# Kernel optimization log

Measured on AMD Instinct MI355X. Metric: run time of the kernel, lower is better.

## Reference

```python
import math
import jax, jax.numpy as jnp
from jax import lax
import numpy as np

D_MODEL = 1024
BATCH = 1
SEQ = 16384
DEPTH = 1
DEC_BATCH = 16
DEC_SEQ = 16
PAST_LEN = 2048

CHUNK = 64
Q_BLOCK = 128
HEAD_DIM = 64
N_DIFF_HEADS = 4
N_FOX_HEADS = 8
A_WIDTH = N_DIFF_HEADS * 2 * HEAD_DIM
B_WIDTH = N_FOX_HEADS * HEAD_DIM
D_FF = ((8 * D_MODEL // 3 + 255) // 256) * 256
NUM_BUCKETS = 32
MAX_DISTANCE = 128
ALPHA = (2 * DEPTH) ** 0.25
BETA = (8 * DEPTH) ** -0.25
FORGET_BIAS = 3.0
LN_EPS = 1e-5
NEG = -1e30
IN_COLS = 3 * A_WIDTH + 3 * B_WIDTH + N_FOX_HEADS + 2 * D_MODEL
SPLITS = [int(v) for v in np.cumsum([A_WIDTH] * 3 + [B_WIDTH] * 3 + [N_FOX_HEADS])]


def layer_norm(x, g, b):
    x32 = x.astype(jnp.float32)
    mu = jnp.mean(x32, axis=-1, keepdims=True)
    var = jnp.mean(jnp.square(x32 - mu), axis=-1, keepdims=True)
    return ((x32 - mu) * lax.rsqrt(var + LN_EPS) * g + b).astype(x.dtype)


def modulation(c, w, b):
    m = jax.nn.silu(c) @ w + b
    return [t[:, None, :] for t in jnp.split(m, 6, axis=-1)]


def t5_bucket(rel):
    nb = NUM_BUCKETS // 2
    ret = jnp.where(rel > 0, nb, 0)
    n = jnp.abs(rel)
    max_exact = nb // 2
    nf = jnp.maximum(n, 1).astype(jnp.float32)
    large = max_exact + (jnp.log(nf / max_exact) / math.log(MAX_DISTANCE / max_exact)
                         * (nb - max_exact)).astype(jnp.int32)
    large = jnp.minimum(large, nb - 1)
    return ret + jnp.where(n < max_exact, n, large)


def mixer_inputs(h, w_in_l, b_forget_l):
    B, T, _ = h.shape
    z = h @ w_in_l
    qa, ka, va, qb, kb, vb, f_logit, gates = jnp.split(z, SPLITS, axis=-1)
    heads_a = lambda a: a.reshape(B, T, N_DIFF_HEADS, 2 * HEAD_DIM)
    heads_b = lambda a: a.reshape(B, T, N_FOX_HEADS, HEAD_DIM)
    logf = jax.nn.log_sigmoid((f_logit + b_forget_l).astype(jnp.float32))
    ga, gb = jnp.split(gates, 2, axis=-1)
    return (heads_a(qa), heads_a(ka), heads_a(va), heads_b(qb), heads_b(kb), heads_b(vb), logf, ga, gb)


def diff_attention(qa, ka, va, q_pos, k_pos, rel_bias, lam):
    mask = (k_pos[None, :] // CHUNK) <= (q_pos[:, None] // CHUNK)
    bias = jnp.transpose(rel_bias[t5_bucket(k_pos[None, :] - q_pos[:, None])], (2, 0, 1)).astype(jnp.float32)
    scale = HEAD_DIM ** -0.5

    def probs(q, k):
        s = jnp.einsum('bqhd,bkhd->bhqk', q, k).astype(jnp.float32) * scale + bias
        return jax.nn.softmax(jnp.where(mask, s, NEG), axis=-1)

    p = probs(qa[..., :HEAD_DIM], ka[..., :HEAD_DIM]) - lam * probs(qa[..., HEAD_DIM:], ka[..., HEAD_DIM:])
    return jnp.einsum('bhqk,bkhe->bqhe', p.astype(va.dtype), va)


def fox_attention(q, k, v, fq, fk, q_pos, k_pos):
    mask = k_pos[None, :] <= q_pos[:, None]
    decay = jnp.transpose(fq, (0, 2, 1))[..., :, None] - jnp.transpose(fk, (0, 2, 1))[..., None, :]
    s = jnp.einsum('bqhd,bkhd->bhqk', q, k).astype(jnp.float32) * (HEAD_DIM ** -0.5) + decay
    p = jax.nn.softmax(jnp.where(mask, s, NEG), axis=-1)
    return jnp.einsum('bhqk,bkhd->bqhd', p.astype(v.dtype), v)


def prompt_attention(qa, ka, va, qb, kb, vb, F, rel_bias, lam):
    B, S = qa.shape[:2]
    k_pos = jnp.arange(S, dtype=jnp.int32)

    def block(i):
        start = i * Q_BLOCK
        sl = lambda a: lax.dynamic_slice_in_dim(a, start, Q_BLOCK, axis=1)
        q_pos = start + jnp.arange(Q_BLOCK, dtype=jnp.int32)
        oa = diff_attention(sl(qa), ka, va, q_pos, k_pos, rel_bias, lam)
        ob = fox_attention(sl(qb), kb, vb, sl(F), F, q_pos, k_pos)
        return oa, ob

    oa, ob = lax.map(block, jnp.arange(S // Q_BLOCK, dtype=jnp.int32))
    unblock = lambda o: jnp.moveaxis(o, 0, 1).reshape(B, S, o.shape[3], o.shape[4])
    return unblock(oa), unblock(ob)


def mixer_output(oa, ob, ga, gb, subln_g_l, w_a, w_b, w_o_l, lam_init):
    B, T = oa.shape[:2]
    oa32 = oa.astype(jnp.float32)
    oa = (oa32 * lax.rsqrt(jnp.mean(jnp.square(oa32), axis=-1, keepdims=True) + LN_EPS)
          * subln_g_l * (1.0 - lam_init)).astype(ob.dtype)
    pa = oa.reshape(B, T, A_WIDTH) @ w_a
    pb = ob.reshape(B, T, B_WIDTH) @ w_b
    return (jax.nn.sigmoid(ga) * pa + jax.nn.sigmoid(gb) * pb) @ w_o_l


def post_mixer(x, y_mix, mod, ln1_g_l, ln1_b_l, ln2_g_l, ln2_b_l, w_ffn_in_l, w_ffn_out_l):
    _, _, gate1, shift2, scale2, gate2 = mod
    x1 = layer_norm(ALPHA * x + gate1 * y_mix, ln1_g_l, ln1_b_l)
    h2 = x1 * (1 + scale2) + shift2
    g, u = jnp.split(h2 @ w_ffn_in_l, 2, axis=-1)
    f = (jax.nn.silu(g) * u) @ w_ffn_out_l
    return layer_norm(ALPHA * x1 + gate2 * f, ln2_g_l, ln2_b_l)


def setup_inputs(seed: int = 0) -> dict:
    key = jax.random.key(seed)
    ks = jax.random.split(key, 32)
    nrm = lambda k, shape, s=1.0: jax.random.normal(k, shape, jnp.float32) * s
    col_scale = jnp.concatenate([
        jnp.ones((2 * A_WIDTH,), jnp.float32), jnp.full((A_WIDTH,), BETA, jnp.float32),
        jnp.ones((2 * B_WIDTH,), jnp.float32), jnp.full((B_WIDTH,), BETA, jnp.float32),
        jnp.ones((N_FOX_HEADS + 2 * D_MODEL,), jnp.float32)])
    return {
        'x_prompt': nrm(ks[0], (BATCH, SEQ, D_MODEL)),
        'x_sample': nrm(ks[1], (DEC_BATCH, DEC_SEQ, D_MODEL)),
        'cache_diff_k': nrm(ks[2], (DEPTH, DEC_BATCH, PAST_LEN, N_DIFF_HEADS, 2 * HEAD_DIM)),
        'cache_diff_v': nrm(ks[3], (DEPTH, DEC_BATCH, PAST_LEN, N_DIFF_HEADS, 2 * HEAD_DIM), BETA),
        'cache_fox_k': nrm(ks[4], (DEPTH, DEC_BATCH, PAST_LEN, N_FOX_HEADS, HEAD_DIM)),
        'cache_fox_v': nrm(ks[5], (DEPTH, DEC_BATCH, PAST_LEN, N_FOX_HEADS, HEAD_DIM), BETA),
        'cache_fox_logf': jax.nn.log_sigmoid(FORGET_BIAS + nrm(ks[6], (DEPTH, DEC_BATCH, PAST_LEN, N_FOX_HEADS))),
        'c_prompt': nrm(ks[7], (BATCH, D_MODEL)),
        'c_sample': nrm(ks[8], (DEC_BATCH, D_MODEL)),
        'w_ada': nrm(ks[9], (DEPTH, D_MODEL, 6 * D_MODEL), D_MODEL ** -0.5),
        'b_ada': nrm(ks[10], (DEPTH, 6 * D_MODEL), 0.02),
        'w_in': nrm(ks[11], (DEPTH, D_MODEL, IN_COLS), D_MODEL ** -0.5) * col_scale,
        'b_forget': FORGET_BIAS + nrm(ks[12], (DEPTH, N_FOX_HEADS), 0.1),
        'lambda_q1': nrm(ks[13], (DEPTH, HEAD_DIM), 0.1),
        'lambda_k1': nrm(ks[14], (DEPTH, HEAD_DIM), 0.1),
        'lambda_q2': nrm(ks[15], (DEPTH, HEAD_DIM), 0.1),
        'lambda_k2': nrm(ks[16], (DEPTH, HEAD_DIM), 0.1),
        'subln_g': 1.0 + nrm(ks[17], (DEPTH, 2 * HEAD_DIM), 0.02),
        'rel_bias': nrm(ks[18], (NUM_BUCKETS, N_DIFF_HEADS), 0.5),
        'w_branch_a': nrm(ks[19], (DEPTH, A_WIDTH, D_MODEL), A_WIDTH ** -0.5 * BETA),
        'w_branch_b': nrm(ks[20], (DEPTH, B_WIDTH, D_MODEL), B_WIDTH ** -0.5 * BETA),
        'w_o': nrm(ks[21], (DEPTH, D_MODEL, D_MODEL), D_MODEL ** -0.5 * BETA),
        'ln1_g': 1.0 + nrm(ks[22], (DEPTH, D_MODEL), 0.02),
        'ln1_b': nrm(ks[23], (DEPTH, D_MODEL), 0.02),
        'ln2_g': 1.0 + nrm(ks[24], (DEPTH, D_MODEL), 0.02),
        'ln2_b': nrm(ks[25], (DEPTH, D_MODEL), 0.02),
        'w_ffn_in': nrm(ks[26], (DEPTH, D_MODEL, 2 * D_FF), D_MODEL ** -0.5 * BETA),
        'w_ffn_out': nrm(ks[27], (DEPTH, D_FF, D_MODEL), D_FF ** -0.5 * BETA),
    }


def reference(x_prompt, x_sample, cache_diff_k, cache_diff_v, cache_fox_k, cache_fox_v, cache_fox_logf,
              c_prompt, c_sample, w_ada, b_ada, w_in, b_forget, lambda_q1, lambda_k1, lambda_q2, lambda_k2,
              subln_g, rel_bias, w_branch_a, w_branch_b, w_o, ln1_g, ln1_b, ln2_g, ln2_b, w_ffn_in, w_ffn_out):
    f32 = jnp.float32
    xp, xs = x_prompt, x_sample
    past = cache_diff_k.shape[2]
    dk_p, dv_p, fk_p, fv_p, fl_p = [], [], [], [], []
    dk_s, dv_s, fk_s, fv_s, fl_s = [], [], [], [], []
    for l in range(DEPTH):
        lam_init = 0.8 - 0.6 * math.exp(-0.3 * l)
        lam = (jnp.exp(jnp.sum(lambda_q1[l].astype(f32) * lambda_k1[l].astype(f32)))
               - jnp.exp(jnp.sum(lambda_q2[l].astype(f32) * lambda_k2[l].astype(f32))) + lam_init)
        ffn_w = (ln1_g[l], ln1_b[l], ln2_g[l], ln2_b[l], w_ffn_in[l], w_ffn_out[l])

        mod_p = modulation(c_prompt, w_ada[l], b_ada[l])
        hp = xp * (1 + mod_p[1]) + mod_p[0]
        qa, ka, va, qb, kb, vb, logf, ga, gb = mixer_inputs(hp, w_in[l], b_forget[l])
        F = jnp.cumsum(logf, axis=1)
        oa, ob = prompt_attention(qa, ka, va, qb, kb, vb, F, rel_bias, lam)
        y_mix = mixer_output(oa, ob, ga, gb, subln_g[l], w_branch_a[l], w_branch_b[l], w_o[l], lam_init)
        xp_next = post_mixer(xp, y_mix, mod_p, *ffn_w)
        dk_p.append(ka); dv_p.append(va); fk_p.append(kb); fv_p.append(vb); fl_p.append(logf.astype(xp.dtype))

        mod_s = modulation(c_sample, w_ada[l], b_ada[l])
        hs = xs * (1 + mod_s[1]) + mod_s[0]
        qa_s, ka_s, va_s, qb_s, kb_s, vb_s, logf_s, ga_s, gb_s = mixer_inputs(hs, w_in[l], b_forget[l])
        T = xs.shape[1]
        k_pos = jnp.arange(past + T, dtype=jnp.int32)
        q_pos = past + jnp.arange(T, dtype=jnp.int32)
        ka_all = jnp.concatenate([cache_diff_k[l], ka_s], axis=1)
        va_all = jnp.concatenate([cache_diff_v[l], va_s], axis=1)
        kb_all = jnp.concatenate([cache_fox_k[l], kb_s], axis=1)
        vb_all = jnp.concatenate([cache_fox_v[l], vb_s], axis=1)
        F_all = jnp.cumsum(jnp.concatenate([cache_fox_logf[l].astype(f32), logf_s], axis=1), axis=1)
        oa_s = diff_attention(qa_s, ka_all, va_all, q_pos, k_pos, rel_bias, lam)
        ob_s = fox_attention(qb_s, kb_all, vb_all, F_all[:, past:], F_all, q_pos, k_pos)
        y_mix_s = mixer_output(oa_s, ob_s, ga_s, gb_s, subln_g[l], w_branch_a[l], w_branch_b[l], w_o[l], lam_init)
        xs_next = post_mixer(xs, y_mix_s, mod_s, *ffn_w)
        dk_s.append(ka_s); dv_s.append(va_s); fk_s.append(kb_s); fv_s.append(vb_s); fl_s.append(logf_s.astype(xs.dtype))

        xp, xs = xp_next, xs_next

    st = lambda lst: jnp.stack(lst, axis=0)
    return (xp, xs, st(dk_p), st(dv_p), st(fk_p), st(fv_p), st(fl_p),
            st(dk_s), st(dv_s), st(fk_s), st(fv_s), st(fl_s))
```

## Files before the change

kernel.hip:

```cpp
#include <hip/hip_runtime.h>
#include <hip/hip_cooperative_groups.h>
#include <cstdint>
#include <cstdio>
namespace cg = cooperative_groups;

#ifndef PROBE_DUP
#define PROBE_DUP -1
#endif
#ifndef PROBE_PV
#define PROBE_PV 0
#endif
#ifndef PROBE_MASK
#define PROBE_MASK 7
#endif
#ifndef MK_N_LAUNCHES
#define MK_N_LAUNCHES 1
#endif

#define LAS __attribute__((address_space(3)))
typedef unsigned short bf16_t;
typedef short bf16x8 __attribute__((ext_vector_type(8)));
typedef short s16x4 __attribute__((ext_vector_type(4)));
typedef float f32x4 __attribute__((ext_vector_type(4)));
typedef float f32x2 __attribute__((ext_vector_type(2)));
typedef float f32x16 __attribute__((ext_vector_type(16)));
typedef unsigned u32x4 __attribute__((ext_vector_type(4)));
typedef unsigned u32x2 __attribute__((ext_vector_type(2)));

constexpr int DM = 1024, SEQ = 16384, DEC_B = 16, DEC_T = 16, NSMP = DEC_B * DEC_T, MT = SEQ + NSMP, PAST = 2048, SKV = PAST + DEC_T;
constexpr int NZ = 5120, DFF = 2816, NFF2 = 2 * DFF, WIN_COLS = 5128;
constexpr float LOG2E = 1.4426950408889634f, C2 = 0.125f * LOG2E, ALPHA = 1.189207115002721f, LN_EPS = 1e-5f;
constexpr int NPH = 11;

constexpr size_t O_Y = 0, O_DKP = (size_t)MT * DM, O_DVP = O_DKP + (size_t)SEQ * 512, O_FKP = O_DVP + (size_t)SEQ * 512, O_FVP = O_FKP + (size_t)SEQ * 512,
                 O_FLP = O_FVP + (size_t)SEQ * 512, O_DKS = O_FLP + (size_t)SEQ * 8, O_DVS = O_DKS + (size_t)NSMP * 512, O_FKS = O_DVS + (size_t)NSMP * 512,
                 O_FVS = O_FKS + (size_t)NSMP * 512, O_FLS = O_FVS + (size_t)NSMP * 512, O_END = O_FLS + (size_t)NSMP * 8;

constexpr size_t MiB = 1u << 20;
constexpr size_t WS_CTL = 0, CTL_BYTES = 64 * 1024;
constexpr size_t WS_MOD = 1 * MiB;
constexpr size_t WS_FP = 2 * MiB;
constexpr size_t WS_FS = 3 * MiB;
constexpr size_t WS_WIN = 8 * MiB;
constexpr size_t WS_WAB = 18 * MiB;
constexpr size_t WS_WO2 = 20 * MiB;
constexpr size_t WS_WFI = 24 * MiB;
constexpr size_t WS_WFO = 35 * MiB;
constexpr size_t WS_XN = 48 * MiB;
constexpr size_t WS_QA = 84 * MiB, WS_KA = 101 * MiB, WS_VA = 118 * MiB, WS_QB = 135 * MiB, WS_KB = 152 * MiB, WS_VB = 169 * MiB;
constexpr size_t WS_ACT = 84 * MiB;
constexpr size_t WS_G = 188 * MiB;
constexpr size_t WS_AB = 254 * MiB;
constexpr size_t WS_OD1 = WS_XN, WS_OD2 = 288 * MiB;
constexpr size_t WS_PF = 304 * MiB, WS_PD = 309 * MiB;
constexpr size_t WS_TB = WS_AB;
constexpr size_t WS_X1B = WS_G;
constexpr size_t WS_SLAB = 288 * MiB;
constexpr size_t WS_ZSL = 320 * MiB;
constexpr size_t WS_END = 342 * MiB;

constexpr int LDS_BYTES = 147456;

struct Args { const float* in[28]; float* out; unsigned char* ws; int ph_lo, ph_hi; };

__device__ __forceinline__ int lane_id_opaque() { int l = (int)__builtin_amdgcn_mbcnt_hi(~0u, __builtin_amdgcn_mbcnt_lo(~0u, 0u)); asm volatile("" : "+v"(l)); return l; }
__device__ __forceinline__ unsigned f2bf(float f) { unsigned u = __builtin_bit_cast(unsigned, f); return (u + 0x7fffu + ((u >> 16) & 1u)) >> 16; }
__device__ __forceinline__ unsigned pk2(float lo, float hi) { return f2bf(lo) | (f2bf(hi) << 16); }
__device__ __forceinline__ float bf2f(unsigned short b) { return __builtin_bit_cast(float, (unsigned)b << 16); }
__device__ __forceinline__ float bflo(unsigned w) { return __builtin_bit_cast(float, w << 16); }
__device__ __forceinline__ float bfhi(unsigned w) { return __builtin_bit_cast(float, w & 0xffff0000u); }
__device__ __forceinline__ float wave_sum(float v) {
#pragma unroll
    for (int o = 1; o < 64; o <<= 1) v += __shfl_xor(v, o);
    return v;
}
__device__ __forceinline__ float sigmoidf_(float x) { return 1.0f / (1.0f + __expf(-x)); }
__device__ __forceinline__ float siluf_(float x) { return x / (1.0f + __expf(-x)); }

namespace pg8 {
constexpr int BM = 256, BK = 64, HALF = 128, HTB = HALF * BK * 2, STAGE_BYTES = 8 * HTB, NXCD = 8, WGM = 8;
__host__ __device__ __forceinline__ int lds_byte(int r, int c) { const int st = (r >> 4) * 2 + (c >> 5), rr = r & 15, cc = c & 31, ob = rr * 64 + cc * 2; return st * 1024 + (ob ^ (((ob >> 9) & 1) << 5)); }
__host__ __device__ __forceinline__ void stage_rc(int b, int& R, int& C) { const int st = b / 1024, sb = b % 1024, swz = sb ^ (((sb >> 9) & 1) << 5); R = (st >> 1) * 16 + swz / 64; C = (st & 1) * 32 + (swz % 64) / 2; }
__host__ __device__ __forceinline__ int perm32(int rho) { const int n = rho >> 4, i = rho & 15; return 8 * (i >> 2) + 4 * n + (i & 3); }

struct Unit { int pm, pn, ks; };
struct Gemm { const bf16_t* A; const bf16_t* Bt; int lda, ldb, K, a_split_pn, a_split_off, kpart; };

struct StaticOrder {
    int nM, nN, nwg, G, c, pm0;
    __device__ void init(int nM_, int nN_, int G_, int c_, int pm0_) { nM = nM_; nN = nN_; nwg = nM * nN; G = G_; c = c_; pm0 = pm0_; }
    __device__ bool next(int i, Unit& u) const {
        const long L = (long)i * G + c; if (L >= nwg) return false;
// ... 196 lines not shown
        asm volatile("" : "+v"(fr), "+v"(fq));
        const int row0 = u.pm * 256 + wr * 64 + fr, c0 = u.pn * 256 + wc * 32 + 8 * fq;
#pragma unroll
        for (int ai = 0; ai < 2; ++ai)
#pragma unroll
            for (int m = 0; m < 4; ++m) { const size_t ro = (size_t)(row0 + ai * 128 + m * 16) * 2048 + c0; const bf16_t* rp = G + ro; bf16_t* wp = GO + ro;
#pragma unroll
                for (int bj = 0; bj < 2; ++bj) { const f32x4 v0 = acc[ai][bj][m][0], v1 = acc[ai][bj][m][1]; const u32x4 gw = *(const u32x4*)(rp + bj * 128);
                    u32x4 w; w.x = pg8::cvt_pk_bf16(v0[0] * bflo(gw.x), v0[1] * bfhi(gw.x)); w.y = pg8::cvt_pk_bf16(v0[2] * bflo(gw.y), v0[3] * bfhi(gw.y));
                    w.z = pg8::cvt_pk_bf16(v1[0] * bflo(gw.z), v1[1] * bfhi(gw.z)); w.w = pg8::cvt_pk_bf16(v1[2] * bflo(gw.w), v1[3] * bfhi(gw.w));
                    *(u32x4*)(wp + bj * 128) = w; } }
    }
};
template <bool BASE_BF16> struct EpiRes {
    static constexpr bool PERM = true;
    const void* base; bf16_t* T; const float* gate;
    __device__ __forceinline__ void operator()(const f32x4 (&acc)[2][2][4][2], const pg8::Unit& u, int wr, int wc, int fr, int fq) const {
        asm volatile("" : "+v"(fr), "+v"(fq));
        const int row0 = u.pm * 256 + wr * 64 + fr, c0 = u.pn * 256 + wc * 32 + 8 * fq;
#pragma unroll
        for (int ai = 0; ai < 2; ++ai)
#pragma unroll
            for (int m = 0; m < 4; ++m) { const size_t ro = (size_t)(row0 + ai * 128 + m * 16) * DM;
#pragma unroll
                for (int bj = 0; bj < 2; ++bj) { const int c = c0 + bj * 128; f32x4 b0, b1;
                    if (BASE_BF16) { const u32x4 bw = *(const u32x4*)((const bf16_t*)base + ro + c); b0 = (f32x4){bflo(bw.x), bfhi(bw.x), bflo(bw.y), bfhi(bw.y)}; b1 = (f32x4){bflo(bw.z), bfhi(bw.z), bflo(bw.w), bfhi(bw.w)}; }
                    else { b0 = *(const f32x4*)((const float*)base + ro + c); b1 = *(const f32x4*)((const float*)base + ro + c + 4); }
                    const f32x4 g0 = *(const f32x4*)(gate + c), g1 = *(const f32x4*)(gate + c + 4);
                    const f32x4 v0 = b0 * ALPHA + g0 * acc[ai][bj][m][0], v1 = b1 * ALPHA + g1 * acc[ai][bj][m][1];
                    u32x4 w; w.x = pg8::cvt_pk_bf16(v0[0], v0[1]); w.y = pg8::cvt_pk_bf16(v0[2], v0[3]); w.z = pg8::cvt_pk_bf16(v1[0], v1[1]); w.w = pg8::cvt_pk_bf16(v1[2], v1[3]);
                    *(u32x4*)(T + ro + c) = w; } }
    }
};
struct EpiSlab {
    static constexpr bool PERM = true;
    float* slab; int ld;
    __device__ __forceinline__ void operator()(const f32x4 (&acc)[2][2][4][2], const pg8::Unit& u, int wr, int wc, int fr, int fq) const {
        asm volatile("" : "+v"(fr), "+v"(fq));
        const int row0 = wr * 64 + fr, c0 = u.pn * 256 + wc * 32 + 8 * fq; float* sb = slab + (size_t)u.ks * NSMP * ld;
#pragma unroll
        for (int ai = 0; ai < 2; ++ai)
#pragma unroll
            for (int m = 0; m < 4; ++m) { float* op = sb + (size_t)(row0 + ai * 128 + m * 16) * ld + c0;
#pragma unroll
                for (int bj = 0; bj < 2; ++bj) { *(f32x4*)(op + bj * 128) = acc[ai][bj][m][0]; *(f32x4*)(op + bj * 128 + 4) = acc[ai][bj][m][1]; } }
    }
};
struct EpiFfn {
    static constexpr bool PERM = true;
    bf16_t* ACT;
    __device__ __forceinline__ void operator()(const f32x4 (&acc)[2][2][4][2], const pg8::Unit& u, int wr, int wc, int fr, int fq) const {
        asm volatile("" : "+v"(fr), "+v"(fq));
        const int row0 = u.pm * 256 + wr * 64 + fr, c0 = u.pn * 128 + wc * 32 + 8 * fq;
#pragma unroll
        for (int ai = 0; ai < 2; ++ai)
#pragma unroll
            for (int m = 0; m < 4; ++m) { const f32x4 g0 = acc[ai][0][m][0], g1 = acc[ai][0][m][1], u0 = acc[ai][1][m][0], u1 = acc[ai][1][m][1];
                u32x4 w; w.x = pg8::cvt_pk_bf16(siluf_(g0[0]) * u0[0], siluf_(g0[1]) * u0[1]); w.y = pg8::cvt_pk_bf16(siluf_(g0[2]) * u0[2], siluf_(g0[3]) * u0[3]);
                w.z = pg8::cvt_pk_bf16(siluf_(g1[0]) * u1[0], siluf_(g1[1]) * u1[1]); w.w = pg8::cvt_pk_bf16(siluf_(g1[2]) * u1[2], siluf_(g1[3]) * u1[3]);
                *(u32x4*)(ACT + (size_t)(row0 + ai * 128 + m * 16) * DFF + c0) = w; }
    }
};

struct Frame {
    LAS unsigned char* lds; unsigned char* ldsg;
    int tid, lane, wave, G, bid;
    const float* const* in; float* out; unsigned char* ws;
};
enum { I_XP = 0, I_XS, I_CDK, I_CDV, I_CFK, I_CFV, I_CFL, I_CP, I_CS, I_WADA, I_BADA, I_WIN, I_BF, I_LQ1, I_LK1, I_LQ2, I_LK2, I_SUBG, I_RELB, I_WA, I_WB, I_WO, I_LN1G, I_LN1B, I_LN2G, I_LN2B, I_WFI, I_WFO };

__device__ __forceinline__ void tr_item(const float* W, int ldw, int src_n0, int k0, bf16_t* WT, int ldt, int dst_row0, int dst_k0, int dup_off, LAS float* scr, int lane) {
#pragma unroll 8
    for (int i = 0; i < 32; ++i) { const int kk = 2 * i + (lane >> 5); scr[kk * 33 + (lane & 31)] = W[(size_t)(k0 + kk) * ldw + src_n0 + (lane & 31)]; }
    asm volatile("s_waitcnt lgkmcnt(0)" ::: "memory");
    const int c = lane & 7;
#pragma unroll
// ... 90 lines not shown
    if (F.lane == 63) sm[F.wave] = inc;
    __syncthreads();
    float base = 0.f;
    for (int w = 0; w < F.wave; ++w) base += sm[w];
    __syncthreads();
    return base + inc - tot;
}
__device__ __forceinline__ void p2_cumsum(Frame& F) {
    LAS float* sm = (LAS float*)F.lds;
    if (F.bid < 8) {
        const int h = F.bid; const float* lf = F.out + O_FLP; float* Fp = (float*)(F.ws + WS_FP) + (size_t)h * SEQ;
        float v[32]; float run = 0.f;
#pragma unroll
        for (int i = 0; i < 32; ++i) { run += lf[(size_t)(32 * F.tid + i) * 8 + h]; v[i] = run; }
        const float off = block_excl_scan(F, run, sm);
#pragma unroll
        for (int i = 0; i < 32; i += 4) *(f32x4*)(Fp + 32 * F.tid + i) = (f32x4){(off + v[i]) * LOG2E, (off + v[i + 1]) * LOG2E, (off + v[i + 2]) * LOG2E, (off + v[i + 3]) * LOG2E};
    } else if (F.bid < 8 + 128) {
        const int b = (F.bid - 8) >> 3, h = (F.bid - 8) & 7;
        const float* cl = F.in[I_CFL] + (size_t)b * PAST * 8; float* Fs = (float*)(F.ws + WS_FS) + (size_t)(b * 8 + h) * SKV;
        float v[4]; float run = 0.f;
#pragma unroll
        for (int i = 0; i < 4; ++i) { run += cl[(size_t)(4 * F.tid + i) * 8 + h]; v[i] = run; }
        const float off = block_excl_scan(F, run, sm);
        *(f32x4*)(Fs + 4 * F.tid) = (f32x4){(off + v[0]) * LOG2E, (off + v[1]) * LOG2E, (off + v[2]) * LOG2E, (off + v[3]) * LOG2E};
        if (F.tid == 511) { float r2 = off + run; const float* ls = F.out + O_FLS + (size_t)b * DEC_T * 8;
            for (int t = 0; t < DEC_T; ++t) { r2 += ls[t * 8 + h]; Fs[PAST + t] = r2 * LOG2E; } }
    }
}

template <bool FINAL> __device__ __forceinline__ void ln_rows(Frame& F, const float* g, const float* b, int KS, int gate_off) {
    const float* mod = (const float*)(F.ws + WS_MOD);
    const bf16_t* T = (const bf16_t*)(F.ws + WS_TB); bf16_t* X1B = (bf16_t*)(F.ws + WS_X1B); bf16_t* XN = (bf16_t*)(F.ws + WS_XN);
    const int gw = F.bid * 8 + F.wave, NGW = F.G * 8;
    for (int m = gw; m < MT; m += NGW) {
        f32x4 v[4]; float s = 0.f;
        if (m < SEQ) {
#pragma unroll
            for (int j = 0; j < 2; ++j) { const u32x4 w = *(const u32x4*)(T + (size_t)m * DM + 8 * F.lane + 512 * j);
                v[2 * j] = (f32x4){bflo(w.x), bfhi(w.x), bflo(w.y), bfhi(w.y)}; v[2 * j + 1] = (f32x4){bflo(w.z), bfhi(w.z), bflo(w.w), bfhi(w.w)}; }
        } else {
            const float* sl = (const float*)(F.ws + WS_SLAB) + (size_t)(m - SEQ) * DM; const float* gp = mod + (size_t)(1 + ((m - SEQ) >> 4)) * 6144 + gate_off;
#pragma unroll
            for (int q = 0; q < 4; ++q) { const int k = 8 * F.lane + 512 * (q >> 1) + 4 * (q & 1); f32x4 a = (f32x4){0.f, 0.f, 0.f, 0.f};
                for (int ks = 0; ks < KS; ++ks) a += *(const f32x4*)(sl + (size_t)ks * NSMP * DM + k);
                f32x4 bs;
                if (FINAL) { const u32x2 w = *(const u32x2*)(X1B + (size_t)m * DM + k); bs = (f32x4){bflo(w.x), bfhi(w.x), bflo(w.y), bfhi(w.y)}; }
                else bs = *(const f32x4*)(F.in[I_XS] + (size_t)(m - SEQ) * DM + k);
                v[q] = bs * ALPHA + *(const f32x4*)(gp + k) * a; } }
#pragma unroll
        for (int q = 0; q < 4; ++q) s += (v[q][0] + v[q][1]) + (v[q][2] + v[q][3]);
        const float mean = wave_sum(s) * (1.f / DM); float s2 = 0.f;
#pragma unroll
        for (int q = 0; q < 4; ++q) { v[q] = v[q] - mean; s2 += (v[q][0] * v[q][0] + v[q][1] * v[q][1]) + (v[q][2] * v[q][2] + v[q][3] * v[q][3]); }
        const float rstd = 1.f / sqrtf(wave_sum(s2) * (1.f / DM) + LN_EPS);
        const int rb = m >= SEQ ? 1 + ((m - SEQ) >> 4) : 0;
#pragma unroll
        for (int q = 0; q < 4; ++q) { const int k = 8 * F.lane + 512 * (q >> 1) + 4 * (q & 1); const f32x4 gg = *(const f32x4*)(g + k), bb = *(const f32x4*)(b + k);
            const f32x4 y = v[q] * rstd * gg + bb;
            if (FINAL) *(f32x4*)(F.out + (size_t)m * DM + k) = y;
            else { u32x2 w; w.x = pk2(y[0], y[1]); w.y = pk2(y[2], y[3]); *(u32x2*)(X1B + (size_t)m * DM + k) = w;
                const f32x4 s2v = *(const f32x4*)(mod + (size_t)rb * 6144 + 4096 + k), t2v = *(const f32x4*)(mod + (size_t)rb * 6144 + 3072 + k);
                const f32x4 h = y * (s2v + 1.0f) + t2v; u32x2 w2; w2.x = pk2(h[0], h[1]); w2.y = pk2(h[2], h[3]); *(u32x2*)(XN + (size_t)m * DM + k) = w2; } }
    }
}

__device__ __forceinline__ int t5_bucket(int rel) {
    const int n = rel < 0 ? -rel : rel; int b;
// ... 427 lines not shown
#pragma unroll
        for (int r = 0; r < 8; ++r) { x[r] = __builtin_amdgcn_exp2f(x[r] - m_run); rs += x[r]; }
        l_run += rs;
        u32x4 w0; w0.x = pg8::cvt_pk_bf16(x[0], x[1]); w0.y = pg8::cvt_pk_bf16(x[2], x[3]); w0.z = pg8::cvt_pk_bf16(x[4], x[5]); w0.w = pg8::cvt_pk_bf16(x[6], x[7]);
        const bf16x8 pa = __builtin_bit_cast(bf16x8, w0);
#pragma unroll
        for (int d = 0; d < NDB; ++d) { const LAS char* vp = lds + vb + d * 64;
            const s16x4 lo = vtr(vp), hi4 = vtr(vp + 8 * VSTR);
            const bf16x8 vf = (bf16x8){lo[0], lo[1], lo[2], lo[3], hi4[0], hi4[1], hi4[2], hi4[3]};
            o[d] = __builtin_amdgcn_mfma_f32_32x32x16_bf16(pa, vf, o[d], 0, 0, 0); }
    };
    for (int i = 0; i < nt; i += 2) {
        const int t = s + 8 * i;
        lwrite(gkA, gvA, gfA); __syncthreads();
        if (i + 2 < nt) gload(gkA, gvA, gfA, t + 16);
        compute(t);
        __syncthreads();
        if (i + 1 >= nt) break;
        lwrite(gkB, gvB, gfB); __syncthreads();
        if (i + 3 < nt) gload(gkB, gvB, gfB, t + 24);
        compute(t + 8);
        __syncthreads();
    }
    l_run += __shfl_xor(l_run, 32);
    float* P = (float*)(F.ws + (KIND == 0 ? WS_PF : WS_PD)) + ((size_t)((b * 8 + s) * 8 + w) * 16) * (DV + 2);
    { float* P0 = P + (size_t)(4 * hi) * (DV + 2) + r32; float* P1 = P0 + 8 * (DV + 2);
#pragma unroll
      for (int d = 0; d < NDB; ++d)
#pragma unroll
          for (int r = 0; r < 4; ++r) { P0[r * (DV + 2) + 32 * d] = o[d][r]; P1[r * (DV + 2) + 32 * d] = o[d][4 + r]; } }
    if (lane < 16) { P[(size_t)lane * (DV + 2) + DV] = m_run; P[(size_t)lane * (DV + 2) + DV + 1] = l_run; }
}

__device__ __forceinline__ void z_reduce(Frame& F) {
    const float* slab = (const float*)(F.ws + WS_ZSL);
    for (int r = F.bid; r < NSMP; r += F.G) {
        for (int ch = F.tid; ch < NZ / 8; ch += 512) {
            const int col = ch * 8; f32x4 a0 = {0.f, 0.f, 0.f, 0.f}, a1 = {0.f, 0.f, 0.f, 0.f};
#pragma unroll
            for (int sl = 0; sl < 4; ++sl) { const float* p = slab + ((size_t)sl * NSMP + r) * NZ + col; a0 += *(const f32x4*)p; a1 += *(const f32x4*)(p + 4); }
            const size_t row = (size_t)SEQ + r;
            if (col < 3072) {
                const int seg = col >> 9, cs = col & 511; const bool isq = (seg == 0 || seg == 3); const float sc = isq ? C2 : 1.0f;
                if (!isq) { const int kk = seg - 1 - (seg > 3 ? 1 : 0); float* ob = F.out + O_DKS + (size_t)kk * NSMP * 512 + (size_t)r * 512 + cs; *(f32x4*)ob = a0; *(f32x4*)(ob + 4) = a1; }
                u32x4 w; w.x = pg8::cvt_pk_bf16(a0[0] * sc, a0[1] * sc); w.y = pg8::cvt_pk_bf16(a0[2] * sc, a0[3] * sc); w.z = pg8::cvt_pk_bf16(a1[0] * sc, a1[1] * sc); w.w = pg8::cvt_pk_bf16(a1[2] * sc, a1[3] * sc);
                *(u32x4*)((bf16_t*)(F.ws + WS_QA + (size_t)seg * (WS_KA - WS_QA)) + row * 512 + cs) = w;
            } else {
                u32x4 w; w.x = pg8::cvt_pk_bf16(sigmoidf_(a0[0]), sigmoidf_(a0[1])); w.y = pg8::cvt_pk_bf16(sigmoidf_(a0[2]), sigmoidf_(a0[3]));
                w.z = pg8::cvt_pk_bf16(sigmoidf_(a1[0]), sigmoidf_(a1[1])); w.w = pg8::cvt_pk_bf16(sigmoidf_(a1[2]), sigmoidf_(a1[3]));
                *(u32x4*)((bf16_t*)(F.ws + WS_G) + row * 2048 + (col - 3072)) = w;
            }
        }
    }
    asm volatile("s_waitcnt vmcnt(0)" ::: "memory");
    __syncthreads();
    if (F.tid == 0) { __builtin_amdgcn_fence(__ATOMIC_RELEASE, "agent"); asm volatile("s_waitcnt vmcnt(0)" ::: "memory");
        __hip_atomic_fetch_add((unsigned*)(F.ws + WS_CTL) + 321, 1u, __ATOMIC_RELAXED, __HIP_MEMORY_SCOPE_AGENT); }
}
__device__ __forceinline__ void z_wait(Frame& F) {
    if (F.tid == 0) { unsigned* w = (unsigned*)(F.ws + WS_CTL) + 321; unsigned sp = 0;
        while (__hip_atomic_load(w, __ATOMIC_RELAXED, __HIP_MEMORY_SCOPE_AGENT) < (unsigned)F.G && ++sp < (1u << 22)) __builtin_amdgcn_s_sleep(2);
        __builtin_amdgcn_fence(__ATOMIC_ACQUIRE, "agent"); asm volatile("s_waitcnt vmcnt(0)" ::: "memory"); }
    __syncthreads();
}

template <int pv = 0> __device__ __forceinline__ void p3_attention(Frame& F, int mask) {
    z_reduce(F);
    LAS float* tab = (LAS float*)(F.lds + AT_TAB);
    for (int i = F.tid; i < 4 * 192; i += 512) { const int h = i / 192, rel = (i % 192) - 128; tab[i] = (F.in[I_RELB][t5_bucket(rel) * 4 + h] - F.in[I_RELB][15 * 4 + h]) * LOG2E; }
    const float lam = lambda_full(F);
    __syncthreads();
    const int x = F.bid & 7, p = (F.bid >> 3) & 31;
    const int spos = F.G == 256 ? (x + p) % 5 : 4;
    for (int j = 0; j < 5; ++j) {
        F.lane = lane_id_opaque(); F.tid = F.wave * 64 + F.lane;
        if (j == spos) {
            if (mask & 4) {
                z_wait(F);
                for (int u = F.bid; u < 256; u += F.G) {
                    F.lane = lane_id_opaque(); F.tid = F.wave * 64 + F.lane;
                    if ((u >> 3) & 1) sample_unit<1>(F, u >> 4, u & 7); else sample_unit<0>(F, u >> 4, u & 7);
                }
            }
        } else if (F.bid < 256) {
            const int i = j - (j > spos ? 1 : 0);
            const int qb = (i & 1) ? p : 63 - p;
            if (i < 2) { if (mask & 1) attn_prompt_diff_half<pv>(F, x >> 1, x & 1, qb); }
            else { if (mask & 2) attn_prompt_fox<pv>(F, x, qb); }
        }
    }
}

#define XB_TMO      128
#define XB_XCNT(j)  (256  + 64 * (j))
#define XB_XSUB(j)  (1280 + 64 * (j))
#define XB_XGEN(j)  (2304 + 64 * (j))
#define XB_TOP      3328
#define XB_TOPGEN   3392
#define XCD_BAR_WORDS 3456
#define XB_SPIN_CAP (1u << 20)
__device__ __forceinline__ unsigned xb_ld(unsigned* p)              { return __hip_atomic_load(p, __ATOMIC_RELAXED, __HIP_MEMORY_SCOPE_AGENT); }
__device__ __forceinline__ unsigned xb_add(unsigned* p, unsigned v) { return __hip_atomic_fetch_add(p, v, __ATOMIC_RELAXED, __HIP_MEMORY_SCOPE_AGENT); }
__device__ __forceinline__ unsigned xb_xcc_id() { return (unsigned)__builtin_amdgcn_s_getreg((3 << 11) | 20) & 0xFu; }
#define XB_SPIN(cond, bar) do { unsigned _sp = 0; while (cond) { __builtin_amdgcn_s_sleep(1); \
    if ((++_sp & 255u) == 0u) { if (xb_ld(&(bar)[XB_TMO])) break; if (_sp > XB_SPIN_CAP) { atomicAdd(&(bar)[XB_TMO], 1u); break; } } } } while (0)
struct XcdBarrier { unsigned* bar; unsigned x; volatile LAS unsigned* st; };
__device__ __forceinline__ XcdBarrier xcd_barrier_post(unsigned* bar, volatile LAS unsigned* st) {
    XcdBarrier b; b.bar = bar; b.x = xb_xcc_id(); b.st = st;
    if (threadIdx.x == 0) (void)xb_add(&bar[XB_XCNT(b.x)], 1u);
    return b;
}
// ... 35 lines not shown
            __builtin_amdgcn_fence(__ATOMIC_ACQUIRE, "agent");
            asm volatile("s_waitcnt vmcnt(0)" ::: "memory");
        }
    }
    __syncthreads();
}

__global__ void __launch_bounds__(512, 2) mega_fwd(Args args) {
    extern __shared__ __attribute__((aligned(16))) unsigned char lds_raw[];
    Frame F;
    F.lds = (LAS unsigned char*)lds_raw; F.ldsg = lds_raw;
    F.tid = threadIdx.x; F.lane = F.tid & 63; F.wave = __builtin_amdgcn_readfirstlane(F.tid >> 6);
    F.G = gridDim.x; F.bid = blockIdx.x;
    F.in = args.in; F.out = args.out; F.ws = args.ws;
    const int lo = args.ph_lo, hi = args.ph_hi;
    cg::grid_group grid = cg::this_grid();
    const bool fused = (hi - lo) > 1;
    volatile LAS unsigned* bst = (volatile LAS unsigned*)(F.lds + AT_MISC + 16);
    if (F.tid == 0) { bst[0] = 0u; bst[1] = 0u; }
    __syncthreads();
    XcdBarrier xbar; xbar.bar = (unsigned*)(F.ws + WS_CTL) + 1024; xbar.x = 0; xbar.st = bst;
    if (fused) xbar = xcd_barrier_post((unsigned*)(F.ws + WS_CTL) + 1024, bst);
#define IN(k) (lo <= (k) && (k) < hi)
#define PB() do { F.lane = lane_id_opaque(); F.tid = F.wave * 64 + F.lane; } while (0)
#define SEAM(k) do { if (IN(k) && IN((k) + 1)) { xcd_barrier(xbar); } } while (0)
    const float* mod = (const float*)(F.ws + WS_MOD);
    if (IN(0)) { PB(); p0_prologue(F); }
    if (IN(0) && IN(1)) __syncthreads(); else SEAM(0);
    if (IN(1)) { PB(); p1_rows(F, IN(0)); } SEAM(1);
    if (IN(2)) { PB();
        p2_cumsum(F);
        __syncthreads();
        pg8::Gemm g{(const bf16_t*)(F.ws + WS_XN), (const bf16_t*)(F.ws + WS_WIN), 1024, 1024, 1024, 1 << 30, 0, 0};
        pg8::StaticOrder S; S.init(SEQ / 256, NZ / 256, F.G, F.bid, 0);
        EpiZ E{F.out, F.ws};
        pg8::gemm_phase<EpiZ, pg8::StaticOrder>(F.lds, g, S, E, F.wave);
        { pg8::Gemm g2{(const bf16_t*)(F.ws + WS_XN), (const bf16_t*)(F.ws + WS_WIN), 1024, 1024, 256, 1 << 30, 0, 256};
          pg8::SplitOrder S2; S2.init(NZ / 256, 4, F.G, F.G - 1 - F.bid, SEQ / 256); EpiSlab E2{(float*)(F.ws + WS_ZSL), NZ};
          pg8::gemm_phase<EpiSlab, pg8::SplitOrder>(F.lds, g2, S2, E2, F.wave); }
#if PROBE_DUP == 2
        pg8::gemm_phase<EpiZ, pg8::StaticOrder>(F.lds, g, S, E, F.wave);
#endif
    } SEAM(2);
    if (IN(3)) { PB(); p3_attention(F, 7);
#if PROBE_DUP == 3
        p3_attention<PROBE_PV>(F, PROBE_MASK);
#endif
    } SEAM(3);
    if (IN(10)) { PB(); p_combine(F);
#if PROBE_DUP == 10
        p_combine(F);
#endif
    } if (IN(10) && IN(4)) xcd_barrier(xbar);
    if (IN(4)) { PB();
        pg8::Gemm g{(const bf16_t*)(F.ws + WS_AB), (const bf16_t*)(F.ws + WS_WAB), 1024, 512, 512, 4, 512, 0};
        pg8::StaticOrder S; S.init(MT / 256, 8, F.G, F.bid, 0);
        EpiGate E{(bf16_t*)(F.ws + WS_G), (bf16_t*)(F.ws + WS_G)};
#if PROBE_DUP == 4
        { EpiGate E2{(bf16_t*)(F.ws + WS_G), (bf16_t*)(F.ws + WS_QA)}; pg8::gemm_phase<EpiGate, pg8::StaticOrder>(F.lds, g, S, E2, F.wave); }
#endif
        pg8::gemm_phase<EpiGate, pg8::StaticOrder>(F.lds, g, S, E, F.wave);
    } SEAM(4);
    if (IN(5)) { PB();
        { pg8::Gemm g2{(const bf16_t*)(F.ws + WS_G), (const bf16_t*)(F.ws + WS_WO2), 2048, 2048, 256, 1 << 30, 0, 256};
          pg8::SplitOrder S2; S2.init(4, 8, F.G, F.bid, SEQ / 256); EpiSlab E2{(float*)(F.ws + WS_SLAB), DM};
          pg8::gemm_phase<EpiSlab, pg8::SplitOrder>(F.lds, g2, S2, E2, F.wave); }
        pg8::Gemm g{(const bf16_t*)(F.ws + WS_G), (const bf16_t*)(F.ws + WS_WO2), 2048, 2048, 2048, 1 << 30, 0, 0};
        pg8::StaticOrder S; S.init(SEQ / 256, 4, F.G, F.bid, 0);
        EpiRes<false> E{(const void*)F.in[I_XP], (bf16_t*)(F.ws + WS_TB), mod + 2048};
        pg8::gemm_phase<EpiRes<false>, pg8::StaticOrder>(F.lds, g, S, E, F.wave);
    } SEAM(5);
    if (IN(6)) { PB(); ln_rows<false>(F, F.in[I_LN1G], F.in[I_LN1B], 8, 2048);
#if PROBE_DUP == 6
        ln_rows<false>(F, F.in[I_LN1G], F.in[I_LN1B], 8, 2048);
#endif
    } SEAM(6);
    if (IN(7)) { PB();
        pg8::Gemm g{(const bf16_t*)(F.ws + WS_XN), (const bf16_t*)(F.ws + WS_WFI), 1024, 1024, 1024, 1 << 30, 0, 0};
        pg8::StaticOrder S; S.init(MT / 256, NFF2 / 256, F.G, F.bid, 0);
        EpiFfn E{(bf16_t*)(F.ws + WS_ACT)};
        pg8::gemm_phase<EpiFfn, pg8::StaticOrder>(F.lds, g, S, E, F.wave);
#if PROBE_DUP == 7
        pg8::gemm_phase<EpiFfn, pg8::StaticOrder>(F.lds, g, S, E, F.wave);
#endif
    } SEAM(7);
    if (IN(8)) { PB();
        { pg8::Gemm g2{(const bf16_t*)(F.ws + WS_ACT), (const bf16_t*)(F.ws + WS_WFO), DFF, DFF, 256, 1 << 30, 0, 256};
          pg8::SplitOrder S2; S2.init(4, 11, F.G, F.bid, SEQ / 256); EpiSlab E2{(float*)(F.ws + WS_SLAB), DM};
          pg8::gemm_phase<EpiSlab, pg8::SplitOrder>(F.lds, g2, S2, E2, F.wave); }
        pg8::Gemm g{(const bf16_t*)(F.ws + WS_ACT), (const bf16_t*)(F.ws + WS_WFO), DFF, DFF, DFF, 1 << 30, 0, 0};
        pg8::StaticOrder S; S.init(SEQ / 256, 4, F.G, F.bid, 0);
        EpiRes<true> E{(const void*)(F.ws + WS_X1B), (bf16_t*)(F.ws + WS_TB), mod + 5120};
        pg8::gemm_phase<EpiRes<true>, pg8::StaticOrder>(F.lds, g, S, E, F.wave);
    } SEAM(8);
    if (IN(9)) { PB(); ln_rows<true>(F, F.in[I_LN2G], F.in[I_LN2B], 11, 5120);
#if PROBE_DUP == 9
        ln_rows<true>(F, F.in[I_LN2G], F.in[I_LN2B], 11, 5120);
#endif
    }
#undef IN
#undef SEAM
}

extern "C" void kernel_launch(void* const* d_in, const int* in_sizes, int n_in, void* d_out, int out_size, void* d_ws, size_t ws_size, hipStream_t stream) {
    static int grid = 0;
    if (grid == 0) {
        if (n_in != 28 || (size_t)out_size != O_END || ws_size < WS_END) { fprintf(stderr, "kernel_launch: unexpected shapes (n_in %d out %d ws %zu)\n", n_in, out_size, ws_size); grid = -1; return; }
        int dev = 0, cus = 0, per_cu = 0;
        hipGetDevice(&dev); hipDeviceGetAttribute(&cus, hipDeviceAttributeMultiprocessorCount, dev);
        hipFuncSetAttribute((const void*)mega_fwd, hipFuncAttributeMaxDynamicSharedMemorySize, LDS_BYTES);
        hipOccupancyMaxActiveBlocksPerMultiprocessor(&per_cu, (const void*)mega_fwd, 512, LDS_BYTES);
        if (per_cu < 1) { fprintf(stderr, "kernel_launch: occupancy query says %d blocks per CU\n", per_cu); per_cu = 1; }
        (void)hipGetLastError();
        grid = cus;
    }
    if (grid < 0) return;
    hipMemsetAsync((char*)d_ws + WS_CTL, 0, CTL_BYTES, stream);
    Args a{};
    for (int i = 0; i < 28; ++i) a.in[i] = (const float*)d_in[i];
    a.out = (float*)d_out; a.ws = (unsigned char*)d_ws;
#if MK_N_LAUNCHES == 1
    a.ph_lo = 0; a.ph_hi = NPH;
    void* kargs[] = {&a};
    hipError_t e = hipLaunchCooperativeKernel((const void*)mega_fwd, dim3(grid), dim3(512), kargs, LDS_BYTES, stream);
    if (e != hipSuccess) fprintf(stderr, "cooperative launch failed: %s\n", hipGetErrorString(e));
#else
// ... 4 lines not shown
```

Measured before the change: 1.359 ms.

## Fuse LayerNorm into residual GEMM epilogues via cross-tile row statistics exchange

The residual epilogues of the output and FFN-down GEMMs now compute per-row mean and M2 partials for each 256-column tile. They exchange these partials through global memory with an atomic counter spin-wait across the four column tiles of a row panel, then apply LayerNorm and modulation directly, writing X1B/XN or the final output. ln_rows now handles only the sample rows. Separately, the sample-row Z projection goes back to the main GEMM over all rows instead of a split-K slab plus reduction, so the z_reduce/z_wait handshake is removed. This cuts a full pass over the T buffer per LN, but the spin-waits require all tiles of a panel to be co-resident and add sync stalls inside the GEMM.

```diff
diff --git a/kernel.hip b/kernel.hip
--- a/kernel.hip
+++ b/kernel.hip
@@ -54,10 +54,12 @@
 constexpr size_t WS_OD1 = WS_XN, WS_OD2 = 288 * MiB;
 constexpr size_t WS_PF = 304 * MiB, WS_PD = 309 * MiB;
 constexpr size_t WS_TB = WS_AB;
-constexpr size_t WS_X1B = WS_G;
+constexpr size_t WS_X1B = WS_AB;
+constexpr size_t WS_XB1 = 5 * MiB, WS_XB2 = 6 * MiB;
+constexpr int CTL_LN1 = 8192, CTL_LN2 = 12288;
+constexpr int LN_LDS = 135168;
 constexpr size_t WS_SLAB = 288 * MiB;
-constexpr size_t WS_ZSL = 320 * MiB;
-constexpr size_t WS_END = 342 * MiB;
+constexpr size_t WS_END = 320 * MiB;
 
 constexpr int LDS_BYTES = 147456;
 
@@ -320,16 +322,107 @@
                     *(u32x4*)(T + ro + c) = w; } }
     }
 };
+struct PanelStats {
+    unsigned* xbuf; unsigned* cnt; float eps;
+    __device__ __forceinline__ void run(const f32x4 (&v)[2][2][4][2], const pg8::Unit& u, int wr, int wc, int fr, int fq, LAS unsigned char* lds, int wid, int lane) const {
+        LAS f32x2* P = (LAS f32x2*)(lds + LN_LDS);
+        LAS f32x2* S = (LAS f32x2*)(lds + LN_LDS + 8192);
+#pragma unroll
+        for (int ai = 0; ai < 2; ++ai)
+#pragma unroll
+            for (int m = 0; m < 4; ++m) {
+                float s = 0.f;
+#pragma unroll
+                for (int bj = 0; bj < 2; ++bj)
+#pragma unroll
+                    for (int n = 0; n < 2; ++n) { const f32x4 x = v[ai][bj][m][n]; s += (x[0] + x[1]) + (x[2] + x[3]); }
+                s += __shfl_xor(s, 16); s += __shfl_xor(s, 32);
+                const float mw = s * (1.0f / 64.0f); float q = 0.f;
+#pragma unroll
+                for (int bj = 0; bj < 2; ++bj)
+#pragma unroll
+                    for (int n = 0; n < 2; ++n) { const f32x4 d = v[ai][bj][m][n] - mw; q += (d[0] * d[0] + d[1] * d[1]) + (d[2] * d[2] + d[3] * d[3]); }
+                q += __shfl_xor(q, 16); q += __shfl_xor(q, 32);
+                if (fq == 0) P[(ai * 128 + wr * 64 + m * 16 + fr) * 4 + wc] = (f32x2){mw, q};
+                __builtin_amdgcn_sched_barrier(0);
+            }
+        asm volatile("s_waitcnt lgkmcnt(0)" ::: "memory"); __builtin_amdgcn_s_barrier(); asm volatile("" ::: "memory");
+        const int row = wid * 32 + (lane & 31);
+        if (lane < 32) {
+            const f32x2 a = P[row * 4 + 0], b = P[row * 4 + 1], c = P[row * 4 + 2], d = P[row * 4 + 3];
+            const float mt = (a.x + b.x + c.x + d.x) * 0.25f;
+            const float da = a.x - mt, db = b.x - mt, dc = c.x - mt, dd = d.x - mt;
+            const float m2 = (a.y + b.y) + (c.y + d.y) + 64.0f * ((da * da + db * db) + (dc * dc + dd * dd));
+            unsigned long long* slot = (unsigned long long*)xbuf + ((size_t)(u.pm * 256 + row) * 4 + u.pn);
+            __hip_atomic_store(slot, ((unsigned long long)__float_as_uint(m2) << 32) | __float_as_uint(mt), __ATOMIC_RELAXED, __HIP_MEMORY_SCOPE_AGENT);
+        }
+        asm volatile("s_waitcnt vmcnt(0)" ::: "memory");
+        if (lane == 0) __hip_atomic_fetch_add(cnt + 64 * u.pm, 1u, __ATOMIC_RELAXED, __HIP_MEMORY_SCOPE_AGENT);
+        if (wid == 0) {
+            unsigned sp = 0;
+            while ((unsigned)__builtin_amdgcn_readfirstlane(__hip_atomic_load(cnt + 64 * u.pm, __ATOMIC_RELAXED, __HIP_MEMORY_SCOPE_AGENT)) < 32u && ++sp < (1u << 21)) __builtin_amdgcn_s_sleep(2);
+            __builtin_amdgcn_fence(__ATOMIC_ACQUIRE, "agent");
+        }
+        asm volatile("s_waitcnt vmcnt(0) lgkmcnt(0)" ::: "memory"); __builtin_amdgcn_s_barrier(); asm volatile("" ::: "memory");
+        if (lane < 32) {
+            const unsigned long long* slot = (const unsigned long long*)xbuf + (size_t)(u.pm * 256 + row) * 4; float mt[4], m2[4]; float ms = 0.f;
+#pragma unroll
+            for (int t = 0; t < 4; ++t) { const unsigned long long w = __hip_atomic_load(slot + t, __ATOMIC_RELAXED, __HIP_MEMORY_SCOPE_AGENT); mt[t] = __uint_as_float((unsigned)w); m2[t] = __uint_as_float((unsigned)(w >> 32)); ms += mt[t]; }
+            const float mean = ms * 0.25f; float q = 0.f;
+#pragma unroll
+            for (int t = 0; t < 4; ++t) { const float dm = mt[t] - mean; q += m2[t] + 256.0f * dm * dm; }
+            S[row] = (f32x2){mean, 1.0f / sqrtf(q * (1.0f / 1024.0f) + eps)};
+        }
+        asm volatile("s_waitcnt lgkmcnt(0)" ::: "memory"); __builtin_amdgcn_s_barrier(); asm volatile("" ::: "memory");
+    }
+};
+template <bool FINAL> struct EpiResLn {
+    static constexpr bool PERM = true;
+    const void* base; const float* gate; const float* lg; const float* lb; const float* mod; bf16_t* X1B; bf16_t* XN; float* out; PanelStats st; LAS unsigned char* lds;
+    __device__ __forceinline__ void operator()(f32x4 (&acc)[2][2][4][2], const pg8::Unit& u, int wr, int wc, int fr, int fq) const {
+        asm volatile("" : "+v"(fr), "+v"(fq));
+        const int row0 = u.pm * 256 + wr * 64 + fr, c0 = u.pn * 256 + wc * 32 + 8 * fq;
+#pragma unroll
+        for (int ai = 0; ai < 2; ++ai)
+#pragma unroll
+            for (int m = 0; m < 4; ++m) { int rr_ = row0 + ai * 128 + m * 16; asm volatile("" : "+v"(rr_)); const size_t ro = (size_t)rr_ * DM;
+#pragma unroll
+                for (int bj = 0; bj < 2; ++bj) { int c = c0 + bj * 128; asm volatile("" : "+v"(c)); f32x4 b0, b1;
+                    if (FINAL) { const u32x4 bw = *(const u32x4*)((const bf16_t*)base + ro + c); b0 = (f32x4){bflo(bw.x), bfhi(bw.x), bflo(bw.y), bfhi(bw.y)}; b1 = (f32x4){bflo(bw.z), bfhi(bw.z), bflo(bw.w), bfhi(bw.w)}; }
+                    else { b0 = *(const f32x4*)((const float*)base + ro + c); b1 = *(const f32x4*)((const float*)base + ro + c + 4); }
+                    const f32x4 g0 = *(const f32x4*)(gate + c), g1 = *(const f32x4*)(gate + c + 4);
+                    acc[ai][bj][m][0] = b0 * ALPHA + g0 * acc[ai][bj][m][0]; acc[ai][bj][m][1] = b1 * ALPHA + g1 * acc[ai][bj][m][1];
+                    asm volatile("" : "+v"(acc[ai][bj][m][0]), "+v"(acc[ai][bj][m][1])); }
+                __builtin_amdgcn_sched_barrier(0); }
+        st.run(acc, u, wr, wc, fr, fq, lds, wr * 4 + wc, fq * 16 + fr);
+        const LAS f32x2* S = (const LAS f32x2*)(lds + LN_LDS + 8192);
+#pragma unroll
+        for (int ai = 0; ai < 2; ++ai)
+#pragma unroll
+            for (int m = 0; m < 4; ++m) { int r = ai * 128 + wr * 64 + m * 16 + fr; asm volatile("" : "+v"(r)); const f32x2 sr = S[r]; const size_t ro = (size_t)(u.pm * 256 + r) * DM;
+#pragma unroll
+                for (int bj = 0; bj < 2; ++bj) { int c = c0 + bj * 128; asm volatile("" : "+v"(c));
+                    const f32x4 y0 = (acc[ai][bj][m][0] - sr.x) * sr.y * *(const f32x4*)(lg + c) + *(const f32x4*)(lb + c);
+                    const f32x4 y1 = (acc[ai][bj][m][1] - sr.x) * sr.y * *(const f32x4*)(lg + c + 4) + *(const f32x4*)(lb + c + 4);
+                    if (FINAL) { *(f32x4*)(out + ro + c) = y0; *(f32x4*)(out + ro + c + 4) = y1; }
+                    else { u32x4 w; w.x = pg8::cvt_pk_bf16(y0[0], y0[1]); w.y = pg8::cvt_pk_bf16(y0[2], y0[3]); w.z = pg8::cvt_pk_bf16(y1[0], y1[1]); w.w = pg8::cvt_pk_bf16(y1[2], y1[3]);
+                        *(u32x4*)(X1B + ro + c) = w;
+                        const f32x4 h0 = y0 * (*(const f32x4*)(mod + 4096 + c) + 1.0f) + *(const f32x4*)(mod + 3072 + c), h1 = y1 * (*(const f32x4*)(mod + 4096 + c + 4) + 1.0f) + *(const f32x4*)(mod + 3072 + c + 4);
+                        u32x4 w2; w2.x = pg8::cvt_pk_bf16(h0[0], h0[1]); w2.y = pg8::cvt_pk_bf16(h0[2], h0[3]); w2.z = pg8::cvt_pk_bf16(h1[0], h1[1]); w2.w = pg8::cvt_pk_bf16(h1[2], h1[3]);
+                        *(u32x4*)(XN + ro + c) = w2; } }
+                __builtin_amdgcn_sched_barrier(0); }
+    }
+};
 struct EpiSlab {
     static constexpr bool PERM = true;
-    float* slab; int ld;
+    float* slab;
     __device__ __forceinline__ void operator()(const f32x4 (&acc)[2][2][4][2], const pg8::Unit& u, int wr, int wc, int fr, int fq) const {
         asm volatile("" : "+v"(fr), "+v"(fq));
-        const int row0 = wr * 64 + fr, c0 = u.pn * 256 + wc * 32 + 8 * fq; float* sb = slab + (size_t)u.ks * NSMP * ld;
+        const int row0 = wr * 64 + fr, c0 = u.pn * 256 + wc * 32 + 8 * fq; float* sb = slab + (size_t)u.ks * NSMP * DM;
 #pragma unroll
         for (int ai = 0; ai < 2; ++ai)
 #pragma unroll
-            for (int m = 0; m < 4; ++m) { float* op = sb + (size_t)(row0 + ai * 128 + m * 16) * ld + c0;
+            for (int m = 0; m < 4; ++m) { float* op = sb + (size_t)(row0 + ai * 128 + m * 16) * DM + c0;
 #pragma unroll
                 for (int bj = 0; bj < 2; ++bj) { *(f32x4*)(op + bj * 128) = acc[ai][bj][m][0]; *(f32x4*)(op + bj * 128 + 4) = acc[ai][bj][m][1]; } }
     }
@@ -486,8 +579,8 @@
 template <bool FINAL> __device__ __forceinline__ void ln_rows(Frame& F, const float* g, const float* b, int KS, int gate_off) {
     const float* mod = (const float*)(F.ws + WS_MOD);
     const bf16_t* T = (const bf16_t*)(F.ws + WS_TB); bf16_t* X1B = (bf16_t*)(F.ws + WS_X1B); bf16_t* XN = (bf16_t*)(F.ws + WS_XN);
-    const int gw = F.bid * 8 + F.wave, NGW = F.G * 8;
-    for (int m = gw; m < MT; m += NGW) {
+    const int gw = F.wave * F.G + F.bid, NGW = F.G * 8;
+    for (int m = SEQ + gw; m < MT; m += NGW) {
         f32x4 v[4]; float s = 0.f;
         if (m < SEQ) {
 #pragma unroll
@@ -981,40 +1074,7 @@
     if (lane < 16) { P[(size_t)lane * (DV + 2) + DV] = m_run; P[(size_t)lane * (DV + 2) + DV + 1] = l_run; }
 }
 
-__device__ __forceinline__ void z_reduce(Frame& F) {
-    const float* slab = (const float*)(F.ws + WS_ZSL);
-    for (int r = F.bid; r < NSMP; r += F.G) {
-        for (int ch = F.tid; ch < NZ / 8; ch += 512) {
-            const int col = ch * 8; f32x4 a0 = {0.f, 0.f, 0.f, 0.f}, a1 = {0.f, 0.f, 0.f, 0.f};
-#pragma unroll
-            for (int sl = 0; sl < 4; ++sl) { const float* p = slab + ((size_t)sl * NSMP + r) * NZ + col; a0 += *(const f32x4*)p; a1 += *(const f32x4*)(p + 4); }
-            const size_t row = (size_t)SEQ + r;
-            if (col < 3072) {
-                const int seg = col >> 9, cs = col & 511; const bool isq = (seg == 0 || seg == 3); const float sc = isq ? C2 : 1.0f;
-                if (!isq) { const int kk = seg - 1 - (seg > 3 ? 1 : 0); float* ob = F.out + O_DKS + (size_t)kk * NSMP * 512 + (size_t)r * 512 + cs; *(f32x4*)ob = a0; *(f32x4*)(ob + 4) = a1; }
-                u32x4 w; w.x = pg8::cvt_pk_bf16(a0[0] * sc, a0[1] * sc); w.y = pg8::cvt_pk_bf16(a0[2] * sc, a0[3] * sc); w.z = pg8::cvt_pk_bf16(a1[0] * sc, a1[1] * sc); w.w = pg8::cvt_pk_bf16(a1[2] * sc, a1[3] * sc);
-                *(u32x4*)((bf16_t*)(F.ws + WS_QA + (size_t)seg * (WS_KA - WS_QA)) + row * 512 + cs) = w;
-            } else {
-                u32x4 w; w.x = pg8::cvt_pk_bf16(sigmoidf_(a0[0]), sigmoidf_(a0[1])); w.y = pg8::cvt_pk_bf16(sigmoidf_(a0[2]), sigmoidf_(a0[3]));
-                w.z = pg8::cvt_pk_bf16(sigmoidf_(a1[0]), sigmoidf_(a1[1])); w.w = pg8::cvt_pk_bf16(sigmoidf_(a1[2]), sigmoidf_(a1[3]));
-                *(u32x4*)((bf16_t*)(F.ws + WS_G) + row * 2048 + (col - 3072)) = w;
-            }
-        }
-    }
-    asm volatile("s_waitcnt vmcnt(0)" ::: "memory");
-    __syncthreads();
-    if (F.tid == 0) { __builtin_amdgcn_fence(__ATOMIC_RELEASE, "agent"); asm volatile("s_waitcnt vmcnt(0)" ::: "memory");
-        __hip_atomic_fetch_add((unsigned*)(F.ws + WS_CTL) + 321, 1u, __ATOMIC_RELAXED, __HIP_MEMORY_SCOPE_AGENT); }
-}
-__device__ __forceinline__ void z_wait(Frame& F) {
-    if (F.tid == 0) { unsigned* w = (unsigned*)(F.ws + WS_CTL) + 321; unsigned sp = 0;
-        while (__hip_atomic_load(w, __ATOMIC_RELAXED, __HIP_MEMORY_SCOPE_AGENT) < (unsigned)F.G && ++sp < (1u << 22)) __builtin_amdgcn_s_sleep(2);
-        __builtin_amdgcn_fence(__ATOMIC_ACQUIRE, "agent"); asm volatile("s_waitcnt vmcnt(0)" ::: "memory"); }
-    __syncthreads();
-}
-
 template <int pv = 0> __device__ __forceinline__ void p3_attention(Frame& F, int mask) {
-    z_reduce(F);
     LAS float* tab = (LAS float*)(F.lds + AT_TAB);
     for (int i = F.tid; i < 4 * 192; i += 512) { const int h = i / 192, rel = (i % 192) - 128; tab[i] = (F.in[I_RELB][t5_bucket(rel) * 4 + h] - F.in[I_RELB][15 * 4 + h]) * LOG2E; }
     const float lam = lambda_full(F);
@@ -1025,7 +1085,6 @@
         F.lane = lane_id_opaque(); F.tid = F.wave * 64 + F.lane;
         if (j == spos) {
             if (mask & 4) {
-                z_wait(F);
                 for (int u = F.bid; u < 256; u += F.G) {
                     F.lane = lane_id_opaque(); F.tid = F.wave * 64 + F.lane;
                     if ((u >> 3) & 1) sample_unit<1>(F, u >> 4, u & 7); else sample_unit<0>(F, u >> 4, u & 7);
@@ -1127,12 +1186,9 @@
         p2_cumsum(F);
         __syncthreads();
         pg8::Gemm g{(const bf16_t*)(F.ws + WS_XN), (const bf16_t*)(F.ws + WS_WIN), 1024, 1024, 1024, 1 << 30, 0, 0};
-        pg8::StaticOrder S; S.init(SEQ / 256, NZ / 256, F.G, F.bid, 0);
+        pg8::StaticOrder S; S.init(MT / 256, NZ / 256, F.G, F.bid, 0);
         EpiZ E{F.out, F.ws};
         pg8::gemm_phase<EpiZ, pg8::StaticOrder>(F.lds, g, S, E, F.wave);
-        { pg8::Gemm g2{(const bf16_t*)(F.ws + WS_XN), (const bf16_t*)(F.ws + WS_WIN), 1024, 1024, 256, 1 << 30, 0, 256};
-          pg8::SplitOrder S2; S2.init(NZ / 256, 4, F.G, F.G - 1 - F.bid, SEQ / 256); EpiSlab E2{(float*)(F.ws + WS_ZSL), NZ};
-          pg8::gemm_phase<EpiSlab, pg8::SplitOrder>(F.lds, g2, S2, E2, F.wave); }
 #if PROBE_DUP == 2
         pg8::gemm_phase<EpiZ, pg8::StaticOrder>(F.lds, g, S, E, F.wave);
 #endif
@@ -1158,12 +1214,13 @@
     } SEAM(4);
     if (IN(5)) { PB();
         { pg8::Gemm g2{(const bf16_t*)(F.ws + WS_G), (const bf16_t*)(F.ws + WS_WO2), 2048, 2048, 256, 1 << 30, 0, 256};
-          pg8::SplitOrder S2; S2.init(4, 8, F.G, F.bid, SEQ / 256); EpiSlab E2{(float*)(F.ws + WS_SLAB), DM};
+          pg8::SplitOrder S2; S2.init(4, 8, F.G, F.bid, SEQ / 256); EpiSlab E2{(float*)(F.ws + WS_SLAB)};
           pg8::gemm_phase<EpiSlab, pg8::SplitOrder>(F.lds, g2, S2, E2, F.wave); }
         pg8::Gemm g{(const bf16_t*)(F.ws + WS_G), (const bf16_t*)(F.ws + WS_WO2), 2048, 2048, 2048, 1 << 30, 0, 0};
         pg8::StaticOrder S; S.init(SEQ / 256, 4, F.G, F.bid, 0);
-        EpiRes<false> E{(const void*)F.in[I_XP], (bf16_t*)(F.ws + WS_TB), mod + 2048};
-        pg8::gemm_phase<EpiRes<false>, pg8::StaticOrder>(F.lds, g, S, E, F.wave);
+        EpiResLn<false> E{(const void*)F.in[I_XP], mod + 2048, F.in[I_LN1G], F.in[I_LN1B], mod, (bf16_t*)(F.ws + WS_X1B), (bf16_t*)(F.ws + WS_XN), nullptr,
+                          PanelStats{(unsigned*)(F.ws + WS_XB1), (unsigned*)(F.ws + WS_CTL) + CTL_LN1, LN_EPS}, F.lds};
+        pg8::gemm_phase<EpiResLn<false>, pg8::StaticOrder>(F.lds, g, S, E, F.wave);
     } SEAM(5);
     if (IN(6)) { PB(); ln_rows<false>(F, F.in[I_LN1G], F.in[I_LN1B], 8, 2048);
 #if PROBE_DUP == 6
@@ -1181,12 +1238,13 @@
     } SEAM(7);
     if (IN(8)) { PB();
         { pg8::Gemm g2{(const bf16_t*)(F.ws + WS_ACT), (const bf16_t*)(F.ws + WS_WFO), DFF, DFF, 256, 1 << 30, 0, 256};
-          pg8::SplitOrder S2; S2.init(4, 11, F.G, F.bid, SEQ / 256); EpiSlab E2{(float*)(F.ws + WS_SLAB), DM};
+          pg8::SplitOrder S2; S2.init(4, 11, F.G, F.bid, SEQ / 256); EpiSlab E2{(float*)(F.ws + WS_SLAB)};
           pg8::gemm_phase<EpiSlab, pg8::SplitOrder>(F.lds, g2, S2, E2, F.wave); }
         pg8::Gemm g{(const bf16_t*)(F.ws + WS_ACT), (const bf16_t*)(F.ws + WS_WFO), DFF, DFF, DFF, 1 << 30, 0, 0};
         pg8::StaticOrder S; S.init(SEQ / 256, 4, F.G, F.bid, 0);
-        EpiRes<true> E{(const void*)(F.ws + WS_X1B), (bf16_t*)(F.ws + WS_TB), mod + 5120};
-        pg8::gemm_phase<EpiRes<true>, pg8::StaticOrder>(F.lds, g, S, E, F.wave);
+        EpiResLn<true> E{(const void*)(F.ws + WS_X1B), mod + 5120, F.in[I_LN2G], F.in[I_LN2B], mod, nullptr, nullptr, F.out,
+                         PanelStats{(unsigned*)(F.ws + WS_XB2), (unsigned*)(F.ws + WS_CTL) + CTL_LN2, LN_EPS}, F.lds};
+        pg8::gemm_phase<EpiResLn<true>, pg8::StaticOrder>(F.lds, g, S, E, F.wave);
     } SEAM(8);
     if (IN(9)) { PB(); ln_rows<true>(F, F.in[I_LN2G], F.in[I_LN2B], 11, 5120);
 #if PROBE_DUP == 9
```

Measured after the change: 1.323 ms. 1.03x faster.
